# Optimization experiments

Measured on AMD Instinct MI355X. Metric: run time of the kernel, lower is better.

Reference implementation:

```python
"""Hybrid autoregressive decoder trunk: 4 layers of a macaron hybrid block.

Even layers: token mixing by two parallel head groups sharing ONE combined input
projection and ONE output projection:
  A) multi-head latent attention (low-rank q / kv compression, decoupled rotary key),
  B) chunked causal spatial-gating MLP (gMLP SGU over 128-position chunks).
Odd layers: short gated depthwise convolution mixer (LFM2 style).
Every layer: x += 0.5*FFN_pre(norm x); x += Mixer(norm x); x += 0.5*FFN_post(norm x).
Final RMSNorm.

Inputs:  x (BATCH, SEQ, D_MODEL) float32, positions (BATCH, SEQ) int32, weights.
Output:  (BATCH, SEQ, D_MODEL).
"""
import jax, jax.numpy as jnp
from jax import lax

D_MODEL = 1024
BATCH = 1
SEQ = 16384
DEPTH = 4

MLA_HEADS = 8
QK_NOPE_DIM = 64
QK_ROPE_DIM = 32
V_HEAD_DIM = 64
Q_LORA_RANK = 384
KV_LORA_RANK = 256
ROPE_THETA = 10000.0
Q_BLOCK = 128
SG_GROUPS = 8
SG_GROUP_DIM = 64
SG_WIDTH = SG_GROUPS * SG_GROUP_DIM
SG_CHUNK = 128
CONV_WIDTH = D_MODEL
CONV_K = 3
D_FF = 2816
NORM_EPS = 1e-6

MLA_OUT = MLA_HEADS * V_HEAD_DIM
MIX_WIDTH = MLA_OUT + SG_WIDTH
QK_HEAD_DIM = QK_NOPE_DIM + QK_ROPE_DIM
EVEN_IN = Q_LORA_RANK + KV_LORA_RANK + QK_ROPE_DIM + 2 * SG_WIDTH
N_EVEN = (DEPTH + 1) // 2
N_ODD = DEPTH // 2


def rms_norm(x, g):
    x32 = x.astype(jnp.float32)
    y = x32 * lax.rsqrt(jnp.mean(x32 * x32, axis=-1, keepdims=True) + NORM_EPS)
    return (y * g.astype(jnp.float32)).astype(x.dtype)


def swiglu(h, w_gate, w_up, w_down):
    return (jax.nn.silu(h @ w_gate) * (h @ w_up)) @ w_down


def rope_tables(positions):
    inv_freq = ROPE_THETA ** (-jnp.arange(0, QK_ROPE_DIM, 2, dtype=jnp.float32) / QK_ROPE_DIM)
    ang = positions.astype(jnp.float32)[..., None] * inv_freq
    return jnp.cos(ang), jnp.sin(ang)


def apply_rope(t, cos, sin):
    t32 = t.astype(jnp.float32)
    t1, t2 = jnp.split(t32, 2, axis=-1)
    out = jnp.concatenate([t1 * cos - t2 * sin, t1 * sin + t2 * cos], axis=-1)
    return out.astype(t.dtype)


def mla_attention(q_nope, q_rope, k_nope, k_rope, v):
    B, S, H, _ = q_nope.shape
    nb = S // Q_BLOCK
    scale = QK_HEAD_DIM ** -0.5
    k_idx = jnp.arange(S)

    def to_blocks(t):
        return jnp.moveaxis(t.reshape(B, nb, Q_BLOCK, *t.shape[2:]), 1, 0)

    def one_block(args):
        qn, qr, i = args
        s = (jnp.einsum('bqhd,bkhd->bhqk', qn, k_nope, preferred_element_type=jnp.float32)
             + jnp.einsum('bqhr,bkr->bhqk', qr, k_rope, preferred_element_type=jnp.float32)) * scale
        q_idx = i * Q_BLOCK + jnp.arange(Q_BLOCK)
        s = jnp.where(k_idx[None, :] <= q_idx[:, None], s, -jnp.inf)
        p = jax.nn.softmax(s, axis=-1).astype(v.dtype)
        return jnp.einsum('bhqk,bkhd->bqhd', p, v)

    out = lax.map(one_block, (to_blocks(q_nope), to_blocks(q_rope), jnp.arange(nb)))
    return jnp.moveaxis(out, 0, 1).reshape(B, S, H * V_HEAD_DIM)


def spatial_gating(z, sg_norm, sg_w, sg_b):
    u, v = jnp.split(z, 2, axis=-1)
    v = rms_norm(v, sg_norm)
    B, S, _ = v.shape
    nc = S // SG_CHUNK
    v = v.reshape(B, nc, SG_CHUNK, SG_GROUPS, SG_GROUP_DIM)
    w = sg_w * jnp.tril(jnp.ones((SG_CHUNK, SG_CHUNK), dtype=sg_w.dtype))
    mixed = jnp.einsum('gts,bnsgc->bntgc', w, v) + sg_b.T[None, None, :, :, None]
    return u * mixed.reshape(B, S, SG_WIDTH)


def mla_sgu_mixer(h, cos, sin, w_in, q_norm, w_uq, kv_norm, w_ukv, sg_norm, sg_w, sg_b, w_out):
    B, S, _ = h.shape
    proj = h @ w_in
    c_q, c_kv, k_rope, z = jnp.split(
        proj, [Q_LORA_RANK, Q_LORA_RANK + KV_LORA_RANK, Q_LORA_RANK + KV_LORA_RANK + QK_ROPE_DIM], axis=-1)
    q = (rms_norm(c_q, q_norm) @ w_uq).reshape(B, S, MLA_HEADS, QK_HEAD_DIM)
    q_nope = q[..., :QK_NOPE_DIM]
    q_rope = apply_rope(q[..., QK_NOPE_DIM:], cos[:, :, None, :], sin[:, :, None, :])
    k_rope = apply_rope(k_rope, cos, sin)
    kv = (rms_norm(c_kv, kv_norm) @ w_ukv).reshape(B, S, MLA_HEADS, QK_NOPE_DIM + V_HEAD_DIM)
    k_nope, v = kv[..., :QK_NOPE_DIM], kv[..., QK_NOPE_DIM:]
    attn = mla_attention(q_nope, q_rope, k_nope, k_rope, v)
    sg = spatial_gating(jax.nn.gelu(z, approximate=False), sg_norm, sg_w, sg_b)
    return jnp.concatenate([attn, sg], axis=-1) @ w_out


def short_conv_mixer(h, w_in, conv_w, w_out):
    b_gate, c_gate, z = jnp.split(h @ w_in, 3, axis=-1)
    y = lax.conv_general_dilated(
        c_gate * z, conv_w[:, None, :], window_strides=(1,), padding=[(CONV_K - 1, 0)],
        dimension_numbers=('NWC', 'WIO', 'NWC'), feature_group_count=CONV_WIDTH)
    return (b_gate * y) @ w_out


def setup_inputs(seed: int = 0) -> dict:
    key = jax.random.key(seed)
    keys = iter(jax.random.split(key, 32))
    f32 = jnp.float32

    def dense(shape, fan_in):
        return jax.random.normal(next(keys), shape, f32) * (fan_in ** -0.5)

    def gain(shape):
        return 1.0 + 0.1 * jax.random.normal(next(keys), shape, f32)

    x = jax.random.normal(next(keys), (BATCH, SEQ, D_MODEL), f32)
    offset = jax.random.randint(next(keys), (BATCH, 1), 0, 1024, dtype=jnp.int32)
    positions = offset + jnp.arange(SEQ, dtype=jnp.int32)[None, :]
    return {
        "x": x,
        "positions": positions,
        "ffn_pre_norm": gain((DEPTH, D_MODEL)),
        "ffn_pre_w_gate": dense((DEPTH, D_MODEL, D_FF), D_MODEL),
        "ffn_pre_w_up": dense((DEPTH, D_MODEL, D_FF), D_MODEL),
        "ffn_pre_w_down": dense((DEPTH, D_FF, D_MODEL), D_FF),
        "mix_norm": gain((DEPTH, D_MODEL)),
        "ffn_post_norm": gain((DEPTH, D_MODEL)),
        "ffn_post_w_gate": dense((DEPTH, D_MODEL, D_FF), D_MODEL),
        "ffn_post_w_up": dense((DEPTH, D_MODEL, D_FF), D_MODEL),
        "ffn_post_w_down": dense((DEPTH, D_FF, D_MODEL), D_FF),
        "even_w_in": dense((N_EVEN, D_MODEL, EVEN_IN), D_MODEL),
        "q_norm": gain((N_EVEN, Q_LORA_RANK)),
        "w_uq": dense((N_EVEN, Q_LORA_RANK, MLA_HEADS * QK_HEAD_DIM), Q_LORA_RANK),
        "kv_norm": gain((N_EVEN, KV_LORA_RANK)),
        "w_ukv": dense((N_EVEN, KV_LORA_RANK, MLA_HEADS * (QK_NOPE_DIM + V_HEAD_DIM)), KV_LORA_RANK),
        "sg_norm": gain((N_EVEN, SG_WIDTH)),
        "sg_w": dense((N_EVEN, SG_GROUPS, SG_CHUNK, SG_CHUNK), SG_CHUNK),
        "sg_b": gain((N_EVEN, SG_GROUPS, SG_CHUNK)),
        "even_w_out": dense((N_EVEN, MIX_WIDTH, D_MODEL), MIX_WIDTH),
        "conv_w_in": dense((N_ODD, D_MODEL, 3 * CONV_WIDTH), D_MODEL),
        "conv_w": dense((N_ODD, CONV_K, CONV_WIDTH), CONV_K),
        "conv_w_out": dense((N_ODD, CONV_WIDTH, D_MODEL), CONV_WIDTH),
        "final_norm": gain((D_MODEL,)),
    }


def reference(x, positions, ffn_pre_norm, ffn_pre_w_gate, ffn_pre_w_up, ffn_pre_w_down,
              mix_norm, ffn_post_norm, ffn_post_w_gate, ffn_post_w_up, ffn_post_w_down,
              even_w_in, q_norm, w_uq, kv_norm, w_ukv, sg_norm, sg_w, sg_b, even_w_out,
              conv_w_in, conv_w, conv_w_out, final_norm):
    cos, sin = rope_tables(positions)
    for layer in range(DEPTH):
        x = x + 0.5 * swiglu(rms_norm(x, ffn_pre_norm[layer]),
                             ffn_pre_w_gate[layer], ffn_pre_w_up[layer], ffn_pre_w_down[layer])
        h = rms_norm(x, mix_norm[layer])
        if layer % 2 == 0:
            e = layer // 2
            x = x + mla_sgu_mixer(h, cos, sin, even_w_in[e], q_norm[e], w_uq[e], kv_norm[e],
                                  w_ukv[e], sg_norm[e], sg_w[e], sg_b[e], even_w_out[e])
        else:
            o = layer // 2
            x = x + short_conv_mixer(h, conv_w_in[o], conv_w[o], conv_w_out[o])
        x = x + 0.5 * swiglu(rms_norm(x, ffn_post_norm[layer]),
                             ffn_post_w_gate[layer], ffn_post_w_up[layer], ffn_post_w_down[layer])
    return rms_norm(x, final_norm)
```

## Files before the change

kernel.hip:

```cpp
#include <hip/hip_runtime.h>
#include <hip/hip_cooperative_groups.h>
#include <cstdio>
#include <cstdint>
#include <cmath>
namespace cg = cooperative_groups;
namespace pg8 {
#define PG8_LAS __attribute__((address_space(3)))
typedef unsigned short bf16_t;
typedef short bf16x8 __attribute__((ext_vector_type(8)));
typedef float f32x4 __attribute__((ext_vector_type(4)));
typedef unsigned u32x4 __attribute__((ext_vector_type(4)));
constexpr int BM = 256, BK = 64, HALF = 128, HTB = HALF * BK * 2  , STAGE_BYTES = 8 * HTB, NXCD = 8, WGM = 8;

__host__ __device__ __forceinline__ int lds_byte(int r, int c) { const int st = (r >> 4) * 2 + (c >> 5), rr = r & 15, cc = c & 31, ob = rr * 64 + cc * 2; return st * 1024 + (ob ^ (((ob >> 9) & 1) << 5)); }
__host__ __device__ __forceinline__ void stage_rc(int b, int& R, int& C) { const int st = b / 1024, sb = b % 1024, swz = sb ^ (((sb >> 9) & 1) << 5); R = (st >> 1) * 16 + swz / 64; C = (st & 1) * 32 + (swz % 64) / 2; }
__host__ __device__ __forceinline__ int perm32(int rho) { const int n = rho >> 4, i = rho & 15; return 8 * (i >> 2) + 4 * n + (i & 3); }

struct Unit { int pm, pn; };
struct Gemm { const bf16_t* A; const bf16_t* Bt; int M, N, K, lda, ldb; };

struct StaticOrder {
    int nM, nN, nwg, G, c;
    __host__ __device__ void init(int M, int N, int G_, int c_) { nM = M / BM; nN = N / BM; nwg = nM * nN; G = G_; c = c_; }
    __host__ __device__ bool next(int i, Unit& u) const {
// ... 410 lines not shown
                    for (int n = 0; n < 2; ++n)
#pragma unroll
                        for (int j = 0; j < 4; ++j) v[n * 4 + j] = acc[ai][bj][m][n][j] * rs;
                    if (do_gelu) {
#pragma unroll
                        for (int i = 0; i < 8; i += 2) { const f32x2 g = pg8::gelu_pk((f32x2){v[i], v[i + 1]}); v[i] = g.x; v[i + 1] = g.y; }
                    }
                    if (do_rope) {
                        const f32x4 c0 = *(const f32x4*)(cs + (size_t)row * 16 + 8 * (fq & 1)), c1 = *(const f32x4*)(cs + (size_t)row * 16 + 8 * (fq & 1) + 4);
                        const f32x4 s0 = *(const f32x4*)(sn + (size_t)row * 16 + 8 * (fq & 1)), s1 = *(const f32x4*)(sn + (size_t)row * 16 + 8 * (fq & 1) + 4);
                        const float sg = (fq < 2) ? -1.f : 1.f;
#pragma unroll
                        for (int i = 0; i < 8; ++i) {
                            const float pt = __shfl_xor(v[i], 32);
                            const float cc = i < 4 ? c0[i & 3] : c1[i & 3], sv = i < 4 ? s0[i & 3] : s1[i & 3];
                            v[i] = v[i] * cc + sg * pt * sv;
                        }
                    }
                    if (sidx) {
                        float sq = 0.f;
#pragma unroll
                        for (int i = 0; i < 8; ++i) sq += v[i] * v[i];
                        sq += __shfl_xor(sq, 16); sq += __shfl_xor(sq, 32);
                        if (fq == 0) st[(size_t)row * 16 + (u.pn * 2 + bj - sbase) * 4 + wc] = sq;
                    }
                    u32x4 w; w.x = pk_bf16(v[0], v[1]); w.y = pk_bf16(v[2], v[3]); w.z = pk_bf16(v[4], v[5]); w.w = pk_bf16(v[6], v[7]);
                    *(u32x4*)(base + (size_t)row * ldo + col0) = w;
                }
        }
    }
};

struct Job { const float* W; int K, N; bf16_t* dst; const float* gain; int mode; float scale; };
enum { M_PLAIN = 0, M_GATE, M_UP, M_EVENIN, M_Q, M_KV, M_CONVIN };
constexpr float Q_SCALE = 0.10206207261596577f * 1.4426950408889634f;

__device__ __forceinline__ int job_items(int j) {
    if (j < 24) { const int t = j % 6; return (t == 2 || t == 5) ? 44 * 32 : 16 * 88; }
    if (j < 32) { const int t = (j - 24) & 3; return t == 0 ? 16 * 53 : (t == 1 ? 6 * 24 : (t == 2 ? 4 * 32 : 16 * 32)); }
    return ((j - 32) & 1) ? 16 * 32 : 16 * 96;
}
__device__ __forceinline__ Job get_job(const Params& p, int j) {
    Job b; b.scale = 1.f; b.gain = nullptr; b.mode = M_PLAIN;
    unsigned char* ws = p.ws;
    if (j < 24) {
        const int l = j / 6, t = j % 6, post = t >= 3, tt = t % 3;
        const float* nrm = p.in[post ? 7 : 2] + l * DM;
        const float* wg = p.in[post ? 8 : 3] + (size_t)l * DM * FF;
        const float* wu = p.in[post ? 9 : 4] + (size_t)l * DM * FF;
        const float* wd = p.in[post ? 10 : 5] + (size_t)l * DM * FF;
        if (tt == 0) { b.W = wg; b.K = DM; b.N = FF; b.dst = (bf16_t*)(ws + OFF_WGU) + (size_t)(2 * l + post) * NGU * DM; b.gain = nrm; b.mode = M_GATE; }
        else if (tt == 1) { b.W = wu; b.K = DM; b.N = FF; b.dst = (bf16_t*)(ws + OFF_WGU) + (size_t)(2 * l + post) * NGU * DM; b.gain = nrm; b.mode = M_UP; }
        else { b.W = wd; b.K = FF; b.N = DM; b.dst = (bf16_t*)(ws + OFF_WD) + (size_t)(2 * l + post) * DM * FF; }
    } else if (j < 32) {
        const int e = (j - 24) >> 2, t = (j - 24) & 3;
        if (t == 0) { b.W = p.in[11] + (size_t)e * DM * 1696; b.K = DM; b.N = 1696; b.dst = (bf16_t*)(ws + OFF_WIN) + (size_t)e * PW * DM; b.gain = p.in[6] + (2 * e) * DM; b.mode = M_EVENIN; }
        else if (t == 1) { b.W = p.in[13] + (size_t)e * 384 * 768; b.K = 384; b.N = 768; b.dst = (bf16_t*)(ws + OFF_WUQ) + (size_t)e * 768 * 384; b.gain = p.in[12] + e * 384; b.mode = M_Q; b.scale = Q_SCALE; }
        else if (t == 2) { b.W = p.in[15] + (size_t)e * 256 * 1024; b.K = 256; b.N = 1024; b.dst = (bf16_t*)(ws + OFF_WUKV) + (size_t)e * 1024 * 256; b.gain = p.in[14] + e * 256; b.mode = M_KV; }
        else { b.W = p.in[19] + (size_t)e * DM * DM; b.K = DM; b.N = DM; b.dst = (bf16_t*)(ws + OFF_WOUT) + (size_t)e * DM * DM; }
    } else {
        const int o = (j - 32) >> 1, t = (j - 32) & 1;
        if (t == 0) { b.W = p.in[20] + (size_t)o * DM * 3072; b.K = DM; b.N = 3072; b.dst = (bf16_t*)(ws + OFF_WCIN) + (size_t)o * 3072 * DM; b.gain = p.in[6] + (2 * o + 1) * DM; b.mode = M_CONVIN; }
        else { b.W = p.in[22] + (size_t)o * DM * DM; b.K = DM; b.N = DM; b.dst = (bf16_t*)(ws + OFF_WCOUT) + (size_t)o * DM * DM; }
    }
    return b;
}
__device__ __forceinline__ int map_row(int mode, int n) {
    switch (mode) {
        case M_GATE: return 256 * (n >> 7) + (n & 127);
        case M_UP: return 256 * (n >> 7) + 128 + (n & 127);
        case M_EVENIN: return n < 672 ? n : n + 96;
        case M_Q: { const int hd = n / 96, d = n - hd * 96; return d < 64 ? hd * 64 + d : 512 + hd * 32 + (d - 64); }
        case M_KV: { const int hd = n >> 7, d = n & 127; return d < 64 ? hd * 64 + d : 512 + hd * 64 + (d - 64); }
        case M_CONVIN: { if (n < 1024) return 2048 + n; if (n < 2048) { const int jn = n - 1024; return 256 * (jn >> 7) + (jn & 127); } const int jn = n - 2048; return 256 * (jn >> 7) + 128 + (jn & 127); }
        default: return n;
    }
}
__device__ __forceinline__ void transpose_item(const Job& jb, LAS float* scr, int item, int lane) {
    const int nblk = jb.N / 32, kb = item / nblk, nb = item - kb * nblk, k0 = 64 * kb, n0 = 32 * nb;
    const int kr = lane >> 3, c4 = (lane & 7) * 4;
    f32x4 v[8]; float gk[8];
#pragma unroll
    for (int i = 0; i < 8; ++i) {
        const int kk = 8 * i + kr;
        v[i] = *(const f32x4*)(jb.W + (size_t)(k0 + kk) * jb.N + n0 + c4);
        gk[i] = (jb.gain ? jb.gain[k0 + kk] : 1.0f) * jb.scale;
    }
#pragma unroll
    for (int i = 0; i < 8; ++i) {
        const int kk = 8 * i + kr;
        LAS float* d = scr + kk * 33 + c4;
        d[0] = v[i][0] * gk[i]; d[1] = v[i][1] * gk[i]; d[2] = v[i][2] * gk[i]; d[3] = v[i][3] * gk[i];
    }
    asm volatile("s_waitcnt lgkmcnt(0)" ::: "memory");
    const int c = lane & 7, r0 = map_row(jb.mode, n0);
#pragma unroll
    for (int j = 0; j < 4; ++j) {
        const int n = (lane >> 3) + 8 * j; const LAS float* s = scr + (8 * c) * 33 + n;
        u32x4 o; o.x = pk_bf16(s[0 * 33], s[1 * 33]); o.y = pk_bf16(s[2 * 33], s[3 * 33]); o.z = pk_bf16(s[4 * 33], s[5 * 33]); o.w = pk_bf16(s[6 * 33], s[7 * 33]);
        *(u32x4*)(jb.dst + (size_t)(r0 + n) * jb.K + k0 + 8 * c) = o;
    }
    asm volatile("s_waitcnt lgkmcnt(0)" ::: "memory");
}

__device__ __forceinline__ void convert_jobs(const Params& p, LAS unsigned char* lds, int j_lo, int j_hi, int w, int nw, int lane, int wave) {
    LAS float* scr = (LAS float*)(lds + wave * 8704);
    int total = 0;
    for (int j = j_lo; j < j_hi; ++j) total += job_items(j);
    for (int it = w; it < total; it += nw) {
        int r = it, j = j_lo;
        for (; j < j_hi; ++j) { const int c = job_items(j); if (r < c) break; r -= c; }
        const Job jb = get_job(p, j);
        transpose_item(jb, scr, r, lane);
    }
}
__device__ __forceinline__ void prologue(const Params& p, LAS unsigned char* lds, int gw, int ngw, int lane, int wave) {
    unsigned char* ws = p.ws;
    {
        float* cs = (float*)(ws + OFF_ROPE); float* sn = cs + S * 16;
        const int* pos = (const int*)p.in[1];
        for (int idx = gw * 64 + lane; idx < S * 16; idx += ngw * 64) {
            const int t = idx >> 4, i = idx & 15;
            const float ang = (float)pos[t] * p.inv_freq[i];
            const double a = (double)ang;
            const double k = rint(a * 0.15915494309189535);
            const double r = a - k * 6.283185307179586;
            const double r2 = r * r;
            double ts = r, ssum = r, tc = 1.0, csum = 1.0;
#pragma unroll 1
            for (int q = 1; q <= 15; ++q) {
                tc *= -r2 / (double)((2 * q - 1) * (2 * q)); csum += tc;
                ts *= -r2 / (double)((2 * q) * (2 * q + 1)); ssum += ts;
            }
            cs[idx] = (float)csum; sn[idx] = (float)ssum;
        }
    }
    {
        const float* x = p.in[0]; bf16_t* XB = (bf16_t*)(ws + OFF_XB); float* ss0 = (float*)(ws + OFF_SS);
        for (int row = gw; row < S; row += ngw) {
            const f32x4* xr = (const f32x4*)(x + (size_t)row * DM) + lane;
            float s = 0.f;
#pragma unroll
            for (int j = 0; j < 4; ++j) {
                const f32x4 v = xr[64 * j];
                u32x2 w; w.x = pk_bf16(v[0], v[1]); w.y = pk_bf16(v[2], v[3]);
                ((u32x2*)(XB + (size_t)row * DM) + lane)[64 * j] = w;
                const float a = __uint_as_float(w.x << 16), b = __uint_as_float(w.x & 0xffff0000u), c = __uint_as_float(w.y << 16), d = __uint_as_float(w.y & 0xffff0000u);
                s += (a * a + b * b) + (c * c + d * d);
            }
#pragma unroll
            for (int o = 1; o < 64; o <<= 1) s += __shfl_xor(s, o);
            if (lane < 16) ss0[(size_t)row * 16 + lane] = (lane == 0) ? s : 0.f;
        }
    }
    {
        const float* sw = p.in[17]; unsigned* wo = (unsigned*)(ws + OFF_WSG);
        for (int i = gw * 64 + lane; i < 2 * 8 * 128 * 64; i += ngw * 64) {
            const int tt = (i >> 6) & 127, s2 = (i & 63) * 2;
            const f32x2 v = *(const f32x2*)(sw + (size_t)i * 2);
            wo[i] = pk_bf16(s2 <= tt ? v[0] : 0.f, s2 + 1 <= tt ? v[1] : 0.f);
        }
    }
    for (int e = 0; e < 2; ++e) {
        u32x4* z = (u32x4*)((bf16_t*)(ws + OFF_WIN) + (size_t)e * PW * DM + (size_t)672 * DM);
        for (int idx = gw * 64 + lane; idx < 96 * DM / 8; idx += ngw * 64) z[idx] = (u32x4){0u, 0u, 0u, 0u};
    }
    convert_jobs(p, lds, 0, 3, gw, ngw, lane, wave);
}

__device__ __forceinline__ void sgu_unit(LAS unsigned char* lds, int unit, const bf16_t* __restrict__ P, const float* __restrict__ ssv,
                                         const bf16_t* __restrict__ wsg, const float* __restrict__ sgb, const float* __restrict__ sgn, bf16_t* __restrict__ MIX) {
    int tid_l = threadIdx.x; asm volatile("" : "+v"(tid_l)); const int tid = tid_l, lane = tid & 63, wid = __builtin_amdgcn_readfirstlane(tid >> 6), r32 = lane & 31, hi = lane >> 5;
    const int chunk = unit >> 1, hf = unit & 1, s0 = chunk * 128;
    LAS float* rv = (LAS float*)lds;
    LAS unsigned short* vT = (LAS unsigned short*)(lds + 1024);
    u32x4 d[8];
#pragma unroll
    for (int i = 0; i < 8; ++i) { const int c = tid + 512 * i, srow = c & 127, part = c >> 7; d[i] = *(const u32x4*)(P + (size_t)(s0 + srow) * PW + P_V + hf * 256 + part * 8); }
    if (tid < 128) rv[tid] = rsqrtf(row_ss(ssv, s0 + tid, 16) * (1.0f / 512.0f) + EPS);
    const int gl = wid & 3, rh = wid >> 2, g = 4 * hf + gl;
    bf16x8 af[2][8];
#pragma unroll
    for (int mt = 0; mt < 2; ++mt)
#pragma unroll
        for (int ks = 0; ks < 8; ++ks) af[mt][ks] = *(const bf16x8*)(wsg + ((size_t)g * 128 + 64 * rh + 32 * mt + r32) * 128 + 16 * ks + 8 * hi);
    u32x2 uu[2][2][4];
#pragma unroll
    for (int mt = 0; mt < 2; ++mt)
#pragma unroll
        for (int nt = 0; nt < 2; ++nt)
#pragma unroll
            for (int rg = 0; rg < 4; ++rg) uu[mt][nt][rg] = *(const u32x2*)(P + (size_t)(s0 + 64 * rh + 32 * mt + r32) * PW + P_U + g * 64 + 32 * nt + 8 * rg + 4 * hi);
    f32x4 gnv[2][4]; float biasv[2];
#pragma unroll
    for (int nt = 0; nt < 2; ++nt)
#pragma unroll
        for (int rg = 0; rg < 4; ++rg) gnv[nt][rg] = *(const f32x4*)(sgn + g * 64 + 32 * nt + 8 * rg + 4 * hi);
#pragma unroll
    for (int mt = 0; mt < 2; ++mt) biasv[mt] = sgb[g * 128 + 64 * rh + 32 * mt + r32];
    __syncthreads();
#pragma unroll
    for (int i = 0; i < 8; ++i) {
        const int c = tid + 512 * i, srow = c & 127, part = c >> 7;
        const float r = rv[srow];
        LAS unsigned short* dst = vT + (size_t)(part * 8) * 136 + srow;
#pragma unroll
        for (int q = 0; q < 4; ++q) {
            const unsigned pk = pk_bf16(__uint_as_float(d[i][q] << 16) * r, __uint_as_float(d[i][q] & 0xffff0000u) * r);
            dst[(2 * q) * 136] = (unsigned short)(pk & 0xffffu); dst[(2 * q + 1) * 136] = (unsigned short)(pk >> 16);
        }
    }
    __syncthreads();
    f32x16 acc[2][2];
#pragma unroll
    for (int a = 0; a < 2; ++a)
#pragma unroll
        for (int b = 0; b < 2; ++b)
#pragma unroll
            for (int r = 0; r < 16; ++r) acc[a][b][r] = 0.f;
#pragma unroll
    for (int mt = 0; mt < 2; ++mt)
#pragma unroll
        for (int ks = 0; ks < 8; ++ks)
#pragma unroll
            for (int nt = 0; nt < 2; ++nt) {
                const bf16x8 bfr = *(const LAS bf16x8*)(vT + (size_t)(gl * 64 + 32 * nt + r32) * 136 + 16 * ks + 8 * hi);
                acc[mt][nt] = __builtin_amdgcn_mfma_f32_32x32x16_bf16(bfr, af[mt][ks], acc[mt][nt], 0, 0, 0);
            }
#pragma unroll
    for (int mt = 0; mt < 2; ++mt) {
        const int tt = 64 * rh + 32 * mt + r32;
        const float bias = biasv[mt];
#pragma unroll
        for (int nt = 0; nt < 2; ++nt)
#pragma unroll
            for (int rg = 0; rg < 4; ++rg) {
                const int col = g * 64 + 32 * nt + 8 * rg + 4 * hi;
                const f32x4 gn = gnv[nt][rg];
                const u32x2 uv = uu[mt][nt][rg];
                const float o0 = __uint_as_float(uv.x << 16) * (gn[0] * acc[mt][nt][4 * rg + 0] + bias);
                const float o1 = __uint_as_float(uv.x & 0xffff0000u) * (gn[1] * acc[mt][nt][4 * rg + 1] + bias);
                const float o2 = __uint_as_float(uv.y << 16) * (gn[2] * acc[mt][nt][4 * rg + 2] + bias);
                const float o3 = __uint_as_float(uv.y & 0xffff0000u) * (gn[3] * acc[mt][nt][4 * rg + 3] + bias);
                u32x2 w; w.x = pk_bf16(o0, o1); w.y = pk_bf16(o2, o3);
                *(u32x2*)(MIX + (size_t)(s0 + tt) * DM + 512 + col) = w;
            }
    }
    __syncthreads();
}

constexpr int AT_KSTR = 208, AT_VSTR = 192, AT_KB = 64 * AT_KSTR, AT_VB = 64 * AT_VSTR;
constexpr float ATT_THR = 8.0f;
#define MX3(a, b, c) __builtin_fmaxf(__builtin_fmaxf((a), (b)), (c))
typedef __bf16 bf16x2_t __attribute__((ext_vector_type(2)));
__device__ __forceinline__ unsigned pk2(float lo, float hi) { f32x2 v = {lo, hi}; bf16x2_t b = __builtin_convertvector(v, bf16x2_t); return __builtin_bit_cast(unsigned, b); }
__device__ __forceinline__ float rowmax32(const f32x16& a, const f32x16& b) {
    float x = MX3(a[0], a[1], b[0]), y = MX3(a[2], a[3], b[1]); x = MX3(x, b[2], b[3]);
#pragma unroll
    for (int r = 4; r < 16; r += 4) { x = MX3(x, a[r], a[r + 1]); y = MX3(y, a[r + 2], a[r + 3]); x = MX3(x, b[r], b[r + 1]); y = MX3(y, b[r + 2], b[r + 3]); }
    return swap32_max(__builtin_fmaxf(x, y));
}
__device__ __forceinline__ void attn_kload(bf16x8 (&kf)[12], const LAS unsigned char* Ks, int r32, int hi) {
#pragma unroll
    for (int d0 = 0; d0 < 6; ++d0) {
        kf[2 * d0] = *(const LAS bf16x8*)(Ks + r32 * AT_KSTR + d0 * 32 + hi * 16);
        kf[2 * d0 + 1] = *(const LAS bf16x8*)(Ks + (32 + r32) * AT_KSTR + d0 * 32 + hi * 16);
    }
}
__device__ __forceinline__ void attn_qk(f32x16& s0, f32x16& s1, const bf16x8 (&kf)[12], const bf16x8 (&qf)[6], const f32x16& negm) {
#pragma unroll
    for (int d0 = 0; d0 < 6; ++d0) {
        if (d0 == 0) { s0 = __builtin_amdgcn_mfma_f32_32x32x16_bf16(kf[0], qf[0], negm, 0, 0, 0); s1 = __builtin_amdgcn_mfma_f32_32x32x16_bf16(kf[1], qf[0], negm, 0, 0, 0); }
        else { s0 = __builtin_amdgcn_mfma_f32_32x32x16_bf16(kf[2 * d0], qf[d0], s0, 0, 0, 0); s1 = __builtin_amdgcn_mfma_f32_32x32x16_bf16(kf[2 * d0 + 1], qf[d0], s1, 0, 0, 0); }
    }
}
__device__ __forceinline__ void attn_mask(f32x16& s0, f32x16& s1, int jb, int qrel, int hi) {
#pragma unroll
    for (int r = 0; r < 16; ++r) {
        const int kv = 64 * jb + crow(r, hi);
        if (kv > qrel) s0[r] = -INFINITY;
        if (kv + 32 > qrel) s1[r] = -INFINITY;
    }
}
__device__ __forceinline__ void attn_unit(LAS unsigned char* lds, const bf16_t* __restrict__ Qb, const bf16_t* __restrict__ KN, const bf16_t* __restrict__ Pb,
                                          const bf16_t* __restrict__ Vb, bf16_t* __restrict__ MIX, int h, int qb) {
    int tid_l = threadIdx.x; asm volatile("" : "+v"(tid_l)); const int tid = tid_l, lane = tid & 63, wid = __builtin_amdgcn_readfirstlane(tid >> 6), r32 = lane & 31, hi = lane >> 5;
    const int qrow = qb * 256 + wid * 32 + r32, qrel = 32 * wid + r32;
    bf16x8 qf[6];
    {
        const bf16_t* qp = Qb + (size_t)qrow * QW;
#pragma unroll
        for (int d0 = 0; d0 < 4; ++d0) qf[d0] = *(const bf16x8*)(qp + h * 64 + d0 * 16 + hi * 8);
#pragma unroll
        for (int d0 = 4; d0 < 6; ++d0) qf[d0] = *(const bf16x8*)(qp + 512 + h * 32 + (d0 - 4) * 16 + hi * 8);
    }
    const int NT = 4 * qb + 4;
    const int ra = tid / 12, pa = tid - ra * 12;
    const int cb = 512 + tid, rb = cb / 12, pb = cb - rb * 12;
    const bf16_t* srcA = pa < 8 ? KN + (size_t)ra * 512 + h * 64 + pa * 8 : Pb + (size_t)ra * PW + P_KR + (pa - 8) * 8;
    const size_t strA = pa < 8 ? (size_t)64 * 512 : (size_t)64 * PW;
    const bf16_t* srcB = pb < 8 ? KN + (size_t)rb * 512 + h * 64 + pb * 8 : Pb + (size_t)rb * PW + P_KR + (pb - 8) * 8;
    const size_t strB = pb < 8 ? (size_t)64 * 512 : (size_t)64 * PW;
    const bf16_t* srcV = Vb + (size_t)(tid >> 3) * 512 + h * 64 + (tid & 7) * 8;
    const int dstA = ra * AT_KSTR + pa * 16, dstB = rb * AT_KSTR + pb * 16, dstV = 2 * AT_KB + (tid >> 3) * AT_VSTR + (tid & 7) * 16;
    const bool hasB = tid < 256;
    u32x4 ga, gb = (u32x4){0u, 0u, 0u, 0u}, gv;
    ga = *(const u32x4*)srcA; gv = *(const u32x4*)srcV; if (hasB) gb = *(const u32x4*)srcB;
    *(LAS u32x4*)(lds + dstA) = ga; *(LAS u32x4*)(lds + dstV) = gv; if (hasB) *(LAS u32x4*)(lds + dstB) = gb;
    ga = *(const u32x4*)(srcA + strA); if (hasB) gb = *(const u32x4*)(srcB + strB);
    *(LAS u32x4*)(lds + AT_KB + dstA) = ga; if (hasB) *(LAS u32x4*)(lds + AT_KB + dstB) = gb;
    __syncthreads();
    float mref = 0.f, lrun = 0.f, mxc;
    f32x16 o0, o1, negm, sA0, sA1, sB0, sB1;
#pragma unroll
    for (int r = 0; r < 16; ++r) { o0[r] = 0.f; o1[r] = 0.f; negm[r] = 0.f; }
    const int i16 = lane & 15, vq = i16 >> 2, vp = i16 & 3, vblk = (lane >> 4) & 1;
    const int voff = 2 * AT_KB + (4 * hi + vq) * AT_VSTR + vblk * 32 + vp * 8;
    { bf16x8 kf0[12]; attn_kload(kf0, lds, r32, hi); attn_qk(sA0, sA1, kf0, qf, negm); }
    if (qb == 0) attn_mask(sA0, sA1, 0, qrel, hi);
    mref = rowmax32(sA0, sA1);
#pragma unroll
    for (int r = 0; r < 16; ++r) { sA0[r] -= mref; sA1[r] -= mref; negm[r] = -mref; }
    mxc = 0.f;
#define ATT_STEP(C0, C1, N0, N1, T) do { \
        const int t_ = (T); const bool more1 = (t_ + 1 < NT), more2 = (t_ + 2 < NT); \
        if (more2) { ga = *(const u32x4*)(srcA + (size_t)(t_ + 2) * strA); if (hasB) gb = *(const u32x4*)(srcB + (size_t)(t_ + 2) * strB); } \
        if (more1) gv = *(const u32x4*)(srcV + (size_t)(t_ + 1) * 64 * 512); \
        if (__any(mxc > ATT_THR)) { \
            const float dl = fmaxf(mxc, 0.f); mref += dl; const float al = __builtin_amdgcn_exp2f(-dl); lrun *= al; \
            _Pragma("unroll") for (int r = 0; r < 16; ++r) { C0[r] -= dl; C1[r] -= dl; negm[r] = -mref; o0[r] *= al; o1[r] *= al; } \
        } \
        const LAS unsigned char* Kn = lds + ((t_ + 1) & 1) * AT_KB; \
        bf16x8 kf[12]; attn_kload(kf, Kn, r32, hi); \
        __builtin_amdgcn_sched_barrier(0); \
        attn_qk(N0, N1, kf, qf, negm); \
        float ps0 = 0.f, ps1 = 0.f, ps2 = 0.f, ps3 = 0.f; \
        _Pragma("unroll") for (int r = 0; r < 16; r += 2) { C0[r] = __builtin_amdgcn_exp2f(C0[r]); C1[r] = __builtin_amdgcn_exp2f(C1[r]); C0[r + 1] = __builtin_amdgcn_exp2f(C0[r + 1]); C1[r + 1] = __builtin_amdgcn_exp2f(C1[r + 1]); \
            ps0 += C0[r]; ps1 += C1[r]; ps2 += C0[r + 1]; ps3 += C1[r + 1]; } \
        lrun += (ps0 + ps1) + (ps2 + ps3); \
        bf16x8 pf[4]; \
        _Pragma("unroll") for (int ks = 0; ks < 2; ++ks) { \
            u32x4 w0, w1; \
            w0.x = pk2(C0[8 * ks + 0], C0[8 * ks + 1]); w0.y = pk2(C0[8 * ks + 2], C0[8 * ks + 3]); w0.z = pk2(C0[8 * ks + 4], C0[8 * ks + 5]); w0.w = pk2(C0[8 * ks + 6], C0[8 * ks + 7]); \
            w1.x = pk2(C1[8 * ks + 0], C1[8 * ks + 1]); w1.y = pk2(C1[8 * ks + 2], C1[8 * ks + 3]); w1.z = pk2(C1[8 * ks + 4], C1[8 * ks + 5]); w1.w = pk2(C1[8 * ks + 6], C1[8 * ks + 7]); \
            asm volatile("" : "+v"(w0), "+v"(w1)); \
            pf[ks] = __builtin_bit_cast(bf16x8, w0); pf[2 + ks] = __builtin_bit_cast(bf16x8, w1); } \
        asm volatile("" : "+v"(lrun)); \
        _Pragma("unroll") for (int i_ = 0; i_ < 12; ++i_) { __builtin_amdgcn_sched_group_barrier(0x008, 1, 0); __builtin_amdgcn_sched_group_barrier(0x002, 7, 0); } \
        __builtin_amdgcn_sched_barrier(0); \
        const LAS unsigned char* Vs = lds + voff + (t_ & 1) * AT_VB; \
        s16x4 vlo[8], vhi[8]; \
        _Pragma("unroll") for (int ks = 0; ks < 4; ++ks) { \
            _Pragma("unroll") for (int db = 0; db < 2; ++db) { \
                const LAS unsigned char* vp0 = Vs + ks * 16 * AT_VSTR + db * 64; \
                vlo[ks * 2 + db] = __builtin_bit_cast(s16x4, __builtin_amdgcn_ds_read_tr16_b64_v4i16((LAS s16x4*)vp0)); \
                vhi[ks * 2 + db] = __builtin_bit_cast(s16x4, __builtin_amdgcn_ds_read_tr16_b64_v4i16((LAS s16x4*)(vp0 + 8 * AT_VSTR))); } } \
        if (t_ + 1 >= 4 * qb) attn_mask(N0, N1, t_ + 1 - 4 * qb, qrel, hi); \
        __builtin_amdgcn_sched_barrier(0); \
        _Pragma("unroll") for (int ks = 0; ks < 4; ++ks) { \
            _Pragma("unroll") for (int db = 0; db < 2; ++db) { \
                const s16x4 lo = vlo[ks * 2 + db], hh = vhi[ks * 2 + db]; \
                const bf16x8 vf = (bf16x8){lo[0], lo[1], lo[2], lo[3], hh[0], hh[1], hh[2], hh[3]}; \
                if (db == 0) o0 = __builtin_amdgcn_mfma_f32_32x32x16_bf16(vf, pf[ks], o0, 0, 0, 0); \
                else o1 = __builtin_amdgcn_mfma_f32_32x32x16_bf16(vf, pf[ks], o1, 0, 0, 0); } } \
        mxc = rowmax32(N0, N1); \
        _Pragma("unroll") for (int i_ = 0; i_ < 8; ++i_) { __builtin_amdgcn_sched_group_barrier(0x008, 1, 1); __builtin_amdgcn_sched_group_barrier(0x002, 3, 1); } \
        __builtin_amdgcn_sched_barrier(0); \
        if (more2) { LAS unsigned char* kd = lds + (t_ & 1) * AT_KB; *(LAS u32x4*)(kd + dstA) = ga; if (hasB) *(LAS u32x4*)(kd + dstB) = gb; } \
        if (more1) *(LAS u32x4*)(lds + ((t_ + 1) & 1) * AT_VB + dstV) = gv; \
        __syncthreads(); \
    } while (0)
    for (int t = 0; t < NT; t += 2) {
        ATT_STEP(sA0, sA1, sB0, sB1, t);
        ATT_STEP(sB0, sB1, sA0, sA1, t + 1);
    }
#undef ATT_STEP
    const float inv = 1.0f / swap32_sum(lrun);
    bf16_t* op = MIX + (size_t)qrow * DM + h * 64 + 4 * hi;
#pragma unroll
    for (int rg = 0; rg < 4; ++rg) {
        u32x2 w0, w1;
        w0.x = pk_bf16(o0[4 * rg] * inv, o0[4 * rg + 1] * inv); w0.y = pk_bf16(o0[4 * rg + 2] * inv, o0[4 * rg + 3] * inv);
        w1.x = pk_bf16(o1[4 * rg] * inv, o1[4 * rg + 1] * inv); w1.y = pk_bf16(o1[4 * rg + 2] * inv, o1[4 * rg + 3] * inv);
        *(u32x2*)(op + 8 * rg) = w0; *(u32x2*)(op + 32 + 8 * rg) = w1;
    }
}

__global__ void __launch_bounds__(NTHREADS, 2) mega_fwd(Params p) {
    extern __shared__ __attribute__((aligned(16))) unsigned char lds_raw[];
    LAS unsigned char* lds = (LAS unsigned char*)lds_raw;
    cg::grid_group grid = cg::this_grid();
    const int G = gridDim.x, bid = blockIdx.x;
    const int ngw = G * NWAVES;
#define LAUNDER_TID() int tid_l = threadIdx.x; asm volatile("" : "+v"(tid_l)); const int tid = tid_l, lane = tid & 63, wave = __builtin_amdgcn_readfirstlane(tid >> 6), gw = bid * NWAVES + wave; (void)tid; (void)lane; (void)gw;
    unsigned char* ws = p.ws;
    float* ssb = (float*)(ws + OFF_SS);
    bf16_t* XB = (bf16_t*)(ws + OFF_XB);
    const float* cs = (const float*)(ws + OFF_ROPE); const float* sn = cs + S * 16;
    int st = 0;
    const int lo = p.step_lo, hi_ = p.step_hi;
    const bool single = (lo == 0 && hi_ >= 1000);
#define RUN (st >= lo && st < hi_)
#define SYNC() do { if (single) xcd_barrier(xbar); ++st; } while (0)

    volatile LAS unsigned* xst = (volatile LAS unsigned*)(lds + LDS_MISC);
    if (threadIdx.x < 2) xst[threadIdx.x] = 0u;
    __syncthreads();
    XcdBarrier xbar; xbar.bar = (unsigned*)(ws + OFF_BAR); xbar.x = 0; xbar.st = xst;
    if (single) xbar = xcd_barrier_post((unsigned*)(ws + OFF_BAR), xst);
    if (p.step_hi < 0) grid.sync();
    if (RUN) { LAUNDER_TID(); prologue(p, lds, gw, ngw, lane, wave); }
    if (single) xcd_barrier(xbar);
    ++st;

    for (int l = 0; l < 4; ++l) {
        for (int sub = 0; sub < 3; ++sub) {
            const bool is_ffn = (sub != 1), even = ((l & 1) == 0);
            const int e = l >> 1;
            const int kin = l * 3 + sub;
            float* ss_in = ssb + (size_t)kin * S * 16; float* ss_out = ssb + (size_t)(kin + 1) * S * 16;
            float* ss_cq = ssb + (size_t)(13 + 3 * e) * S * 16; float* ss_ckv = ss_cq + (size_t)S * 16; float* ss_v = ss_ckv + (size_t)S * 16;
            if (is_ffn || !even) {
                if (RUN) {
                    pg8::Gemm g; pg8::StaticOrder So; EpiPair E;
                    g.A = XB; g.M = S; g.K = DM; g.lda = DM; g.ldb = DM;
                    if (is_ffn) { g.Bt = (const bf16_t*)(ws + OFF_WGU) + (size_t)(2 * l + (sub == 2)) * NGU * DM; g.N = NGU; E.O = (bf16_t*)(ws + OFF_ACT); E.ldo = FF; E.mode = 0; }
                    else { g.Bt = (const bf16_t*)(ws + OFF_WCIN) + (size_t)e * 3072 * DM; g.N = 2048; E.O = (bf16_t*)(ws + OFF_CZ); E.ldo = DM; E.mode = 1; }
                    E.ss = ss_in; E.inv_dim = 1.0f / DM;
                    So.init(S, g.N, G, bid);
                    pg8::gemm_phase<EpiPair, pg8::StaticOrder, true, true>(lds, g, So, E);
                    if (is_ffn) {
                        const int nfull = (64 * 22) % G, nwk = nfull ? G - nfull : G, wk = nfull ? bid - nfull : bid;
                        if (wk >= 0) {
                            LAUNDER_TID();
                            int a0, a1, b0 = 0, b1 = 0;
                            if (sub == 0) { a0 = 6 * l + 3; a1 = 6 * l + 6; if (l == 0) { b0 = 24; b1 = 28; } }
                            else if (l < 3) { const int ln = l + 1; a0 = 6 * ln; a1 = 6 * ln + 3; if (ln & 1) { b0 = 32 + 2 * (ln >> 1); b1 = b0 + 2; } else { b0 = 24 + 4 * (ln >> 1); b1 = b0 + 4; } }
                            else { a0 = 0; a1 = 0; }
                            convert_jobs(p, lds, a0, a1, wk * NWAVES + wave, nwk * NWAVES, lane, wave);
                            convert_jobs(p, lds, b0, b1, wk * NWAVES + wave, nwk * NWAVES, lane, wave);
                        }
                    }
                }
            }
            if (!is_ffn) {
                const int ng = even ? 3 : 1;
                for (int gi = 0; gi < ng; ++gi) {
                    if (RUN) {
                        pg8::Gemm g; pg8::StaticOrder So; EpiRow E;
                        g.M = S; E.split_tiles = 0; E.split_stride = 0; E.gelu_from = 1 << 20; E.rope_pn = -1; E.rope_bj = -1; E.rope_wc = 0; E.cs = cs; E.sn = sn;
                        E.stat_map = 0ull; E.stb = ss_cq;
                        if (!even) {
                            g.A = XB; g.lda = DM; g.K = DM; g.ldb = DM; g.Bt = (const bf16_t*)(ws + OFF_WCIN) + (size_t)e * 3072 * DM + (size_t)2048 * DM; g.N = 1024;
                            E.O = (bf16_t*)(ws + OFF_BG); E.ldo = DM; E.ss = ss_in; E.inv_dim = 1.0f / DM; E.nsl = 16;
                        } else if (gi == 0) {
                            g.A = XB; g.lda = DM; g.K = DM; g.ldb = DM; g.Bt = (const bf16_t*)(ws + OFF_WIN) + (size_t)e * PW * DM; g.N = PW;
                            E.O = (bf16_t*)(ws + OFF_P); E.ldo = PW; E.ss = ss_in; E.inv_dim = 1.0f / DM; E.nsl = 16;
                            E.gelu_from = 3; E.rope_pn = 2; E.rope_bj = 1; E.rope_wc = 0;
                            E.stat_map = 0x1ull | (0x1ull << 4) | (0x1ull << 8) | (0x2ull << 12) | (0x2ull << 16) | (0x3ull << 40) | (0x3ull << 44) | (0x3ull << 48) | (0x3ull << 52);
                        } else if (gi == 1) {
                            g.A = (const bf16_t*)(ws + OFF_P) + P_CKV; g.lda = PW; g.K = 256; g.ldb = 256; g.Bt = (const bf16_t*)(ws + OFF_WUKV) + (size_t)e * 1024 * 256; g.N = 1024;
                            E.O = (bf16_t*)(ws + OFF_KN); E.ldo = 512; E.split_tiles = 2; E.split_stride = (OFF_V - OFF_KN) / 2; E.ss = ss_ckv; E.inv_dim = 1.0f / 256.0f; E.nsl = 8;
                        } else {
                            g.A = (const bf16_t*)(ws + OFF_P) + P_CQ; g.lda = PW; g.K = 384; g.ldb = 384; g.Bt = (const bf16_t*)(ws + OFF_WUQ) + (size_t)e * 768 * 384; g.N = 768;
                            E.O = (bf16_t*)(ws + OFF_Q); E.ldo = QW; E.ss = ss_cq; E.inv_dim = 1.0f / 384.0f; E.nsl = 12; E.rope_pn = 2; E.rope_bj = -1;
                        }
                        So.init(S, g.N, G, bid);
                        pg8::gemm_phase<EpiRow, pg8::StaticOrder, true, true>(lds, g, So, E);
                    }
                    if (even && gi == 0) SYNC();
                }
            }
            SYNC();
            if (!is_ffn) {
                if (RUN) {
                    if (even) {
                        const bf16_t* P = (const bf16_t*)(ws + OFF_P);
                        bf16_t* MIX = (bf16_t*)(ws + OFF_MIX);
                        for (int u = bid; u < 256; u += G)
                            sgu_unit(lds, u, P, ss_v, (const bf16_t*)(ws + OFF_WSG) + (size_t)e * 8 * 128 * 128, p.in[18] + (size_t)e * 8 * 128, p.in[16] + (size_t)e * 512, MIX);
                        for (int u = bid; u < 256; u += G) {
                            const int h = u & 7, s = u >> 3;
                            attn_unit(lds, (const bf16_t*)(ws + OFF_Q), (const bf16_t*)(ws + OFF_KN), P, (const bf16_t*)(ws + OFF_V), MIX, h, 63 - s);
                            attn_unit(lds, (const bf16_t*)(ws + OFF_Q), (const bf16_t*)(ws + OFF_KN), P, (const bf16_t*)(ws + OFF_V), MIX, h, s);
                        }
                    } else {
                        const bf16_t* CZ = (const bf16_t*)(ws + OFF_CZ); const bf16_t* BG = (const bf16_t*)(ws + OFF_BG); bf16_t* Gb = (bf16_t*)(ws + OFF_G);
                        const float* cw = p.in[21] + (size_t)e * 3 * DM;
                        LAUNDER_TID();
                        for (int idx = bid * NTHREADS + tid; idx < S * 128; idx += G * NTHREADS) {
                            const int t = idx >> 7, c8 = (idx & 127) * 8;
                            const u32x4 z0 = *(const u32x4*)(CZ + (size_t)t * DM + c8);
                            const u32x4 z1 = t >= 1 ? *(const u32x4*)(CZ + (size_t)(t - 1) * DM + c8) : (u32x4){0u, 0u, 0u, 0u};
                            const u32x4 z2 = t >= 2 ? *(const u32x4*)(CZ + (size_t)(t - 2) * DM + c8) : (u32x4){0u, 0u, 0u, 0u};
                            const u32x4 bg = *(const u32x4*)(BG + (size_t)t * DM + c8);
                            float o[8];
#pragma unroll
                            for (int i = 0; i < 4; ++i) {
#pragma unroll
                                for (int hlf = 0; hlf < 2; ++hlf) {
                                    const int c = c8 + 2 * i + hlf;
                                    const float a0 = hlf ? __uint_as_float(z0[i] & 0xffff0000u) : __uint_as_float(z0[i] << 16);
                                    const float a1 = hlf ? __uint_as_float(z1[i] & 0xffff0000u) : __uint_as_float(z1[i] << 16);
                                    const float a2 = hlf ? __uint_as_float(z2[i] & 0xffff0000u) : __uint_as_float(z2[i] << 16);
                                    const float bb = hlf ? __uint_as_float(bg[i] & 0xffff0000u) : __uint_as_float(bg[i] << 16);
                                    o[2 * i + hlf] = bb * (cw[c] * a2 + cw[DM + c] * a1 + cw[2 * DM + c] * a0);
                                }
                            }
                            u32x4 w; w.x = pk_bf16(o[0], o[1]); w.y = pk_bf16(o[2], o[3]); w.z = pk_bf16(o[4], o[5]); w.w = pk_bf16(o[6], o[7]);
                            *(u32x4*)(Gb + (size_t)t * DM + c8) = w;
                        }
                    }
                }
                SYNC();
            }
            if (RUN) {
                pg8::Gemm g; pg8::StaticOrder So; EpiRes E;
                g.M = S; g.N = DM;
                if (is_ffn) { g.A = (const bf16_t*)(ws + OFF_ACT); g.K = FF; g.lda = FF; g.ldb = FF; g.Bt = (const bf16_t*)(ws + OFF_WD) + (size_t)(2 * l + (sub == 2)) * DM * FF; E.alpha = 0.5f; }
                else if (even) { g.A = (const bf16_t*)(ws + OFF_MIX); g.K = DM; g.lda = DM; g.ldb = DM; g.Bt = (const bf16_t*)(ws + OFF_WOUT) + (size_t)e * DM * DM; E.alpha = 1.0f; }
                else { g.A = (const bf16_t*)(ws + OFF_G); g.K = DM; g.lda = DM; g.ldb = DM; g.Bt = (const bf16_t*)(ws + OFF_WCOUT) + (size_t)e * DM * DM; E.alpha = 1.0f; }
                E.XB = XB; E.ss_out = ss_out;
                So.init(S, DM, G, bid);
                pg8::gemm_phase<EpiRes, pg8::StaticOrder, true, true>(lds, g, So, E);
            }
            SYNC();
        }
    }
    if (RUN) {
        const float* gn = p.in[23];
        LAUNDER_TID();
        for (int row = gw; row < S; row += ngw) {
            const u32x2* xr = (const u32x2*)(XB + (size_t)row * DM) + lane;
            f32x4 v[4]; float s = 0.f;
#pragma unroll
            for (int j = 0; j < 4; ++j) {
                const u32x2 w = xr[64 * j];
                v[j] = (f32x4){__uint_as_float(w.x << 16), __uint_as_float(w.x & 0xffff0000u), __uint_as_float(w.y << 16), __uint_as_float(w.y & 0xffff0000u)};
                s += (v[j][0] * v[j][0] + v[j][1] * v[j][1]) + (v[j][2] * v[j][2] + v[j][3] * v[j][3]);
            }
#pragma unroll
            for (int o = 1; o < 64; o <<= 1) s += __shfl_xor(s, o);
            const float rs = rsqrtf(s * (1.0f / DM) + EPS);
            f32x4* orow = (f32x4*)(p.out + (size_t)row * DM) + lane;
#pragma unroll
            for (int j = 0; j < 4; ++j) { const f32x4 gg = ((const f32x4*)gn + lane)[64 * j]; orow[64 * j] = v[j] * rs * gg; }
        }
    }
#undef RUN
#undef SYNC
}

#ifndef MK_MULTI
#define MK_MULTI 0
#endif
extern "C" void kernel_launch(void* const* d_in, const int* in_sizes, int n_in, void* d_out, int out_size, void* d_ws, size_t ws_size, hipStream_t stream) {
    static int grid = 0;
    if (grid == 0) {
        if (n_in != 24 || out_size != S * DM || ws_size < WS_END) { fprintf(stderr, "kernel_launch: unexpected problem (n_in %d out %d ws %zu)\n", n_in, out_size, ws_size); grid = -1; return; }
        int dev = 0, cus = 0, per_cu = 0;
        hipGetDevice(&dev);
        hipDeviceGetAttribute(&cus, hipDeviceAttributeMultiprocessorCount, dev);
        if (hipFuncSetAttribute((const void*)mega_fwd, hipFuncAttributeMaxDynamicSharedMemorySize, LDS_BYTES) != hipSuccess) { fprintf(stderr, "hipFuncSetAttribute failed\n"); grid = -1; return; }
        if (hipOccupancyMaxActiveBlocksPerMultiprocessor(&per_cu, (const void*)mega_fwd, NTHREADS, LDS_BYTES) != hipSuccess || per_cu < 1) { fprintf(stderr, "occupancy query failed (%d)\n", per_cu); per_cu = 1; }
        (void)hipGetLastError();
        if (per_cu > 1) per_cu = 1;
        grid = cus * per_cu;
    }
    if (grid < 0) return;
    (void)hipMemsetAsync((char*)d_ws + OFF_BAR, 0, XCD_BAR_WORDS * sizeof(unsigned), stream);
    Params p{};
    for (int i = 0; i < 24; ++i) p.in[i] = (const float*)d_in[i];
    p.out = (float*)d_out; p.ws = (unsigned char*)d_ws;
    for (int i = 0; i < 16; ++i) p.inv_freq[i] = (float)pow(10000.0, -(double)i / 16.0);
#if MK_MULTI
    for (int s = 0; s < 40; ++s) {
        p.step_lo = s; p.step_hi = s + 1;
        hipLaunchKernelGGL(mega_fwd, dim3(grid), dim3(NTHREADS), LDS_BYTES, stream, p);
    }
#else
    p.step_lo = 0; p.step_hi = 1000;
    void* args[] = {&p};
    hipError_t e = hipLaunchCooperativeKernel((const void*)mega_fwd, dim3(grid), dim3(NTHREADS), args, LDS_BYTES, stream);
    if (e != hipSuccess) fprintf(stderr, "cooperative launch failed: %s (grid %d)\n", hipGetErrorString(e), grid);
#endif
}
```

Before: 3.628 ms.

## Deepen attention K/V LDS ring to four stages and sync once per two tiles

The MLA attention inner loop moves from a two-slot K/V LDS double buffer to a four-slot ring. Global loads for tiles t+2..t+4 are issued once per pair of steps, and the LDS writes plus the __syncthreads happen once per two tiles instead of every tile. This halves the number of workgroup barriers and gives the loads a longer latency window. In exchange it needs more LDS for K/V (which may hurt occupancy or clash with other LDS users in the megakernel) and keeps more prefetch registers live.

```diff
diff --git a/kernel.hip b/kernel.hip
--- a/kernel.hip
+++ b/kernel.hip
@@ -736,35 +736,39 @@
     const bf16_t* srcB = pb < 8 ? KN + (size_t)rb * 512 + h * 64 + pb * 8 : Pb + (size_t)rb * PW + P_KR + (pb - 8) * 8;
     const size_t strB = pb < 8 ? (size_t)64 * 512 : (size_t)64 * PW;
     const bf16_t* srcV = Vb + (size_t)(tid >> 3) * 512 + h * 64 + (tid & 7) * 8;
-    const int dstA = ra * AT_KSTR + pa * 16, dstB = rb * AT_KSTR + pb * 16, dstV = 2 * AT_KB + (tid >> 3) * AT_VSTR + (tid & 7) * 16;
+    const int dstA = ra * AT_KSTR + pa * 16, dstB = rb * AT_KSTR + pb * 16, dstV = 4 * AT_KB + (tid >> 3) * AT_VSTR + (tid & 7) * 16;
     const bool hasB = tid < 256;
-    u32x4 ga, gb = (u32x4){0u, 0u, 0u, 0u}, gv;
-    ga = *(const u32x4*)srcA; gv = *(const u32x4*)srcV; if (hasB) gb = *(const u32x4*)srcB;
-    *(LAS u32x4*)(lds + dstA) = ga; *(LAS u32x4*)(lds + dstV) = gv; if (hasB) *(LAS u32x4*)(lds + dstB) = gb;
-    ga = *(const u32x4*)(srcA + strA); if (hasB) gb = *(const u32x4*)(srcB + strB);
-    *(LAS u32x4*)(lds + AT_KB + dstA) = ga; if (hasB) *(LAS u32x4*)(lds + AT_KB + dstB) = gb;
+    u32x4 ga, gb = (u32x4){0u, 0u, 0u, 0u}, gv, ha, hb = (u32x4){0u, 0u, 0u, 0u}, hv;
+    {
+        const u32x4 k0a = *(const u32x4*)srcA, k1a = *(const u32x4*)(srcA + strA), k2a = *(const u32x4*)(srcA + 2 * strA);
+        const u32x4 v0 = *(const u32x4*)srcV, v1 = *(const u32x4*)(srcV + (size_t)64 * 512);
+        u32x4 k0b = gb, k1b = gb, k2b = gb;
+        if (hasB) { k0b = *(const u32x4*)srcB; k1b = *(const u32x4*)(srcB + strB); k2b = *(const u32x4*)(srcB + 2 * strB); }
+        *(LAS u32x4*)(lds + dstA) = k0a; *(LAS u32x4*)(lds + AT_KB + dstA) = k1a; *(LAS u32x4*)(lds + 2 * AT_KB + dstA) = k2a;
+        *(LAS u32x4*)(lds + dstV) = v0; *(LAS u32x4*)(lds + AT_VB + dstV) = v1;
+        if (hasB) { *(LAS u32x4*)(lds + dstB) = k0b; *(LAS u32x4*)(lds + AT_KB + dstB) = k1b; *(LAS u32x4*)(lds + 2 * AT_KB + dstB) = k2b; }
+    }
     __syncthreads();
     float mref = 0.f, lrun = 0.f, mxc;
     f32x16 o0, o1, negm, sA0, sA1, sB0, sB1;
 #pragma unroll
     for (int r = 0; r < 16; ++r) { o0[r] = 0.f; o1[r] = 0.f; negm[r] = 0.f; }
     const int i16 = lane & 15, vq = i16 >> 2, vp = i16 & 3, vblk = (lane >> 4) & 1;
-    const int voff = 2 * AT_KB + (4 * hi + vq) * AT_VSTR + vblk * 32 + vp * 8;
+    const int voff = 4 * AT_KB + (4 * hi + vq) * AT_VSTR + vblk * 32 + vp * 8;
     { bf16x8 kf0[12]; attn_kload(kf0, lds, r32, hi); attn_qk(sA0, sA1, kf0, qf, negm); }
     if (qb == 0) attn_mask(sA0, sA1, 0, qrel, hi);
     mref = rowmax32(sA0, sA1);
 #pragma unroll
     for (int r = 0; r < 16; ++r) { sA0[r] -= mref; sA1[r] -= mref; negm[r] = -mref; }
     mxc = 0.f;
+    __syncthreads();
 #define ATT_STEP(C0, C1, N0, N1, T) do { \
-        const int t_ = (T); const bool more1 = (t_ + 1 < NT), more2 = (t_ + 2 < NT); \
-        if (more2) { ga = *(const u32x4*)(srcA + (size_t)(t_ + 2) * strA); if (hasB) gb = *(const u32x4*)(srcB + (size_t)(t_ + 2) * strB); } \
-        if (more1) gv = *(const u32x4*)(srcV + (size_t)(t_ + 1) * 64 * 512); \
+        const int t_ = (T); \
         if (__any(mxc > ATT_THR)) { \
             const float dl = fmaxf(mxc, 0.f); mref += dl; const float al = __builtin_amdgcn_exp2f(-dl); lrun *= al; \
             _Pragma("unroll") for (int r = 0; r < 16; ++r) { C0[r] -= dl; C1[r] -= dl; negm[r] = -mref; o0[r] *= al; o1[r] *= al; } \
         } \
-        const LAS unsigned char* Kn = lds + ((t_ + 1) & 1) * AT_KB; \
+        const LAS unsigned char* Kn = lds + ((t_ + 1) & 3) * AT_KB; \
         bf16x8 kf[12]; attn_kload(kf, Kn, r32, hi); \
         __builtin_amdgcn_sched_barrier(0); \
         attn_qk(N0, N1, kf, qf, negm); \
@@ -782,7 +786,7 @@
         asm volatile("" : "+v"(lrun)); \
         _Pragma("unroll") for (int i_ = 0; i_ < 12; ++i_) { __builtin_amdgcn_sched_group_barrier(0x008, 1, 0); __builtin_amdgcn_sched_group_barrier(0x002, 7, 0); } \
         __builtin_amdgcn_sched_barrier(0); \
-        const LAS unsigned char* Vs = lds + voff + (t_ & 1) * AT_VB; \
+        const LAS unsigned char* Vs = lds + voff + (t_ & 3) * AT_VB; \
         s16x4 vlo[8], vhi[8]; \
         _Pragma("unroll") for (int ks = 0; ks < 4; ++ks) { \
             _Pragma("unroll") for (int db = 0; db < 2; ++db) { \
@@ -800,13 +804,18 @@
         mxc = rowmax32(N0, N1); \
         _Pragma("unroll") for (int i_ = 0; i_ < 8; ++i_) { __builtin_amdgcn_sched_group_barrier(0x008, 1, 1); __builtin_amdgcn_sched_group_barrier(0x002, 3, 1); } \
         __builtin_amdgcn_sched_barrier(0); \
-        if (more2) { LAS unsigned char* kd = lds + (t_ & 1) * AT_KB; *(LAS u32x4*)(kd + dstA) = ga; if (hasB) *(LAS u32x4*)(kd + dstB) = gb; } \
-        if (more1) *(LAS u32x4*)(lds + ((t_ + 1) & 1) * AT_VB + dstV) = gv; \
-        __syncthreads(); \
     } while (0)
     for (int t = 0; t < NT; t += 2) {
+        const bool m3 = (t + 3 < NT), m4 = (t + 4 < NT), v2 = (t + 2 < NT);
+        if (m3) { ga = *(const u32x4*)(srcA + (size_t)(t + 3) * strA); if (hasB) gb = *(const u32x4*)(srcB + (size_t)(t + 3) * strB); hv = *(const u32x4*)(srcV + (size_t)(t + 3) * 64 * 512); }
+        if (m4) { ha = *(const u32x4*)(srcA + (size_t)(t + 4) * strA); if (hasB) hb = *(const u32x4*)(srcB + (size_t)(t + 4) * strB); }
+        if (v2) gv = *(const u32x4*)(srcV + (size_t)(t + 2) * 64 * 512);
         ATT_STEP(sA0, sA1, sB0, sB1, t);
         ATT_STEP(sB0, sB1, sA0, sA1, t + 1);
+        if (m3) { LAS unsigned char* kd = lds + ((t + 3) & 3) * AT_KB; *(LAS u32x4*)(kd + dstA) = ga; if (hasB) *(LAS u32x4*)(kd + dstB) = gb; *(LAS u32x4*)(lds + ((t + 3) & 3) * AT_VB + dstV) = hv; }
+        if (m4) { LAS unsigned char* kd = lds + ((t + 4) & 3) * AT_KB; *(LAS u32x4*)(kd + dstA) = ha; if (hasB) *(LAS u32x4*)(kd + dstB) = hb; }
+        if (v2) *(LAS u32x4*)(lds + ((t + 2) & 3) * AT_VB + dstV) = gv;
+        __syncthreads();
     }
 #undef ATT_STEP
     const float inv = 1.0f / swap32_sum(lrun);
```

Result: no change. 3.572 ms (median of 3 runs) (-1.6%).
